# Performance work log

Hardware: AMD Instinct MI355X
Metric: run time of the kernel (lower is better)

## Reference

```python
import math
import jax, jax.numpy as jnp
from jax import lax
import numpy as np

D_MODEL = 2048
BATCH = 4
SEQ = 2048
DEPTH = 4

DA_HEADS = 4
DA_HD = 64
DA_W = DA_HEADS * 2 * DA_HD
SW_HEADS = 8
SW_KV = 2
SW_HD = 64
WINDOW = 128
SW_QW = SW_HEADS * SW_HD
SW_KW = SW_KV * SW_HD
MB_HEADS = 8
MB_HD = 64
MB_W = MB_HEADS * MB_HD
MB_BLOCK = 256
MB_TOPK = 3
MB_CHUNK = 32
Q_BLOCK = 128
N_BUCKETS = 32
MAX_DIST = 128
N_ATT_HEADS = DA_HEADS + SW_HEADS + MB_HEADS
N_BRANCH = 3
IN_W = 3 * DA_W + SW_QW + 2 * SW_KW + 3 * MB_W + N_BRANCH * D_MODEL
D_FF = 5632
CONV_W = 3
EPS = 1e-6


def rmsnorm(x, g):
    xf = x.astype(jnp.float32)
    y = xf * lax.rsqrt(jnp.mean(xf * xf, axis=-1, keepdims=True) + EPS)
    return (y * g.astype(jnp.float32)).astype(x.dtype)


def rel_bucket(dist):
    n = jnp.maximum(dist, 0)
    max_exact = N_BUCKETS // 2
    nf = jnp.maximum(n, 1).astype(jnp.float32)
    large = max_exact + (jnp.log(nf / max_exact) / math.log(MAX_DIST / max_exact)
                         * (N_BUCKETS - max_exact)).astype(jnp.int32)
    large = jnp.minimum(large, N_BUCKETS - 1)
    return jnp.where(n < max_exact, n, large)


def diff_attention(q, k, v, lam, lam_init, subln_g, bias_t):
    B, S = q.shape[0], q.shape[1]
    nb = S // Q_BLOCK
    scale = DA_HD ** -0.5
    qb = jnp.moveaxis(q.reshape(B, nb, Q_BLOCK, DA_HEADS, 2, DA_HD), 1, 0)
    kpos = jnp.arange(S)

    def block(args):
        qi, i = args
        qpos = i * Q_BLOCK + jnp.arange(Q_BLOCK)
        dist = qpos[:, None] - kpos[None, :]
        bias = jnp.take(bias_t, rel_bucket(dist), axis=1)
        logits = jnp.einsum('bqhmd,bkhmd->bhmqk', qi, k).astype(jnp.float32) * scale + bias[None, :, None]
        logits = jnp.where(dist >= 0, logits, -jnp.inf)
        p = jax.nn.softmax(logits, axis=-1)
        attn = p[:, :, 0] - lam * p[:, :, 1]
        return jnp.einsum('bhqk,bkhe->bqhe', attn.astype(v.dtype), v)

    o = lax.map(block, (qb, jnp.arange(nb)))
    o = jnp.moveaxis(o, 0, 1).reshape(B, S, DA_HEADS, 2 * DA_HD)
    o = rmsnorm(o, subln_g) * (1.0 - lam_init)
    return o.reshape(B, S, DA_W)


def sliding_window_attention(q, k, v, sinks, bias_t):
    B, S = q.shape[0], q.shape[1]
    nb = S // Q_BLOCK
    G = SW_HEADS // SW_KV
    scale = SW_HD ** -0.5
    qb = q.reshape(B, nb, Q_BLOCK, SW_KV, G, SW_HD)
    kb = k.reshape(B, nb, Q_BLOCK, SW_KV, SW_HD)
    vb = v.reshape(B, nb, Q_BLOCK, SW_KV, SW_HD)
    shift = lambda t: jnp.concatenate([jnp.zeros_like(t[:, :1]), t[:, :-1]], axis=1)
    kc = jnp.concatenate([shift(kb), kb], axis=2)
    vc = jnp.concatenate([shift(vb), vb], axis=2)
    blk = jnp.arange(nb)[:, None] * Q_BLOCK
    qpos = blk + jnp.arange(Q_BLOCK)[None]
    kpos = blk - Q_BLOCK + jnp.arange(2 * Q_BLOCK)[None]
    dist = qpos[:, :, None] - kpos[:, None, :]
    valid = (dist >= 0) & (dist < WINDOW) & (kpos[:, None, :] >= 0)
    bias = jnp.take(bias_t, rel_bucket(dist), axis=1)
    bias = jnp.moveaxis(bias.reshape(SW_KV, G, nb, Q_BLOCK, 2 * Q_BLOCK), 2, 0)
    logits = jnp.einsum('bnqkgd,bnskd->bnkgqs', qb, kc).astype(jnp.float32) * scale + bias[None]
    logits = jnp.where(valid[None, :, None, None], logits, -jnp.inf)
    sink = jnp.broadcast_to(sinks.astype(jnp.float32).reshape(1, 1, SW_KV, G, 1, 1),
                            logits.shape[:-1] + (1,))
    p = jax.nn.softmax(jnp.concatenate([logits, sink], axis=-1), axis=-1)[..., :-1]
    o = jnp.einsum('bnkgqs,bnskd->bnqkgd', p.astype(vc.dtype), vc)
    return o.reshape(B, S, SW_QW)


def moba_attention(q, k, v, bias_t):
    B, S = q.shape[0], q.shape[1]
    nblk = -(-S // MB_BLOCK)
    Sp = nblk * MB_BLOCK
    padw = ((0, 0), (0, Sp - S), (0, 0), (0, 0))
    q, k, v = [jnp.pad(t, padw).transpose(0, 2, 1, 3) for t in (q, k, v)]
    scale = MB_HD ** -0.5
    kblk = k.reshape(B, MB_HEADS, nblk, MB_BLOCK, MB_HD)
    vblk = v.reshape(B, MB_HEADS, nblk, MB_BLOCK, MB_HD)
    kmean = jnp.mean(kblk.astype(jnp.float32), axis=3)
    own = jnp.arange(Sp) // MB_BLOCK
    gate = jnp.einsum('bhtd,bhnd->bhtn', q.astype(jnp.float32), kmean)
    past = jnp.arange(nblk)[None, :] < own[:, None]
    gate = jnp.where(past, gate, -jnp.inf)
    topk = min(MB_TOPK, nblk)
    _, idx = lax.top_k(gate, topk)

    nch = Sp // MB_CHUNK
    per_blk = MB_BLOCK // MB_CHUNK
    qc = q.reshape(B, MB_HEADS, nch, MB_CHUNK, MB_HD).transpose(2, 0, 1, 3, 4)
    idxc = idx.reshape(B, MB_HEADS, nch, MB_CHUNK, topk).transpose(2, 0, 1, 3, 4)
    bi = jnp.arange(B)[:, None, None, None]
    hi = jnp.arange(MB_HEADS)[None, :, None, None]
    hi5 = hi[..., None]
    s_off = jnp.arange(MB_BLOCK)

    def chunk(args):
        qi, ii, c = args
        qpos = c * MB_CHUNK + jnp.arange(MB_CHUNK)
        ob = c // per_blk
        ks = kblk[bi, hi, ii]
        vs = vblk[bi, hi, ii]
        dist_s = qpos[None, None, :, None, None] - (ii[..., None] * MB_BLOCK + s_off)
        ls = (jnp.einsum('bhcd,bhcjsd->bhcjs', qi, ks).astype(jnp.float32) * scale
              + bias_t[hi5, rel_bucket(dist_s)])
        ls = jnp.where((jnp.arange(topk) < ob)[:, None], ls, -jnp.inf)
        ls = ls.reshape(B, MB_HEADS, MB_CHUNK, topk * MB_BLOCK)
        ko = lax.dynamic_slice_in_dim(k, ob * MB_BLOCK, MB_BLOCK, axis=2)
        vo = lax.dynamic_slice_in_dim(v, ob * MB_BLOCK, MB_BLOCK, axis=2)
        dist_o = qpos[:, None] - (ob * MB_BLOCK + s_off)[None, :]
        lo = (jnp.einsum('bhcd,bhsd->bhcs', qi, ko).astype(jnp.float32) * scale
              + jnp.take(bias_t, rel_bucket(dist_o), axis=1)[None])
        lo = jnp.where(dist_o >= 0, lo, -jnp.inf)
        p = jax.nn.softmax(jnp.concatenate([ls, lo], axis=-1), axis=-1).astype(vs.dtype)
        ps = p[..., :topk * MB_BLOCK].reshape(B, MB_HEADS, MB_CHUNK, topk, MB_BLOCK)
        po = p[..., topk * MB_BLOCK:]
        return (jnp.einsum('bhcjs,bhcjsd->bhcd', ps, vs)
                + jnp.einsum('bhcs,bhsd->bhcd', po, vo))

    o = lax.map(chunk, (qc, idxc, jnp.arange(nch)))
    o = o.transpose(1, 0, 3, 2, 4).reshape(B, Sp, MB_W)
    return o[:, :S]


def conv_ffn(h, w_up, conv_w, conv_b, w_down):
    S = h.shape[1]
    u = h @ w_up
    up = jnp.pad(u, ((0, 0), (CONV_W - 1, 0), (0, 0)))
    c = conv_b
    for i in range(CONV_W):
        c = c + up[:, i:i + S] * conv_w[i]
    gate, val = jnp.split(c, 2, axis=-1)
    return (jax.nn.gelu(gate, approximate=True) * val) @ w_down


def setup_inputs(seed: int = 0) -> dict:
    key = jax.random.key(seed)
    ks = jax.random.split(key, 24)
    f32 = jnp.float32
    nrm = lambda k, shape, s: jax.random.normal(k, shape, f32) * s
    gain = lambda k: 1.0 + nrm(k, (DEPTH, D_MODEL), 0.02)
    return {
        "x": nrm(ks[0], (BATCH, SEQ, D_MODEL), 1.0),
        "rel_bias_table": nrm(ks[1], (N_BUCKETS, N_ATT_HEADS), 0.5),
        "w_in": nrm(ks[2], (DEPTH, D_MODEL, IN_W), D_MODEL ** -0.5),
        "b_gate": nrm(ks[3], (DEPTH, N_BRANCH * D_MODEL), 0.1),
        "lam_q1": nrm(ks[4], (DEPTH, DA_HD), 0.1),
        "lam_k1": nrm(ks[5], (DEPTH, DA_HD), 0.1),
        "lam_q2": nrm(ks[6], (DEPTH, DA_HD), 0.1),
        "lam_k2": nrm(ks[7], (DEPTH, DA_HD), 0.1),
        "diff_subln_g": 1.0 + nrm(ks[8], (DEPTH, 2 * DA_HD), 0.02),
        "sinks": nrm(ks[9], (DEPTH, SW_HEADS), 0.5),
        "w_oa": nrm(ks[10], (DEPTH, DA_W, D_MODEL), DA_W ** -0.5),
        "w_ob": nrm(ks[11], (DEPTH, SW_QW, D_MODEL), SW_QW ** -0.5),
        "w_oc": nrm(ks[12], (DEPTH, MB_W, D_MODEL), MB_W ** -0.5),
        "w_out": nrm(ks[13], (DEPTH, D_MODEL, D_MODEL), D_MODEL ** -0.5),
        "pre_mix_g": gain(ks[14]),
        "post_mix_g": gain(ks[15]),
        "pre_ffn_g": gain(ks[16]),
        "post_ffn_g": gain(ks[17]),
        "w_up": nrm(ks[18], (DEPTH, D_MODEL, 2 * D_FF), D_MODEL ** -0.5),
        "conv_w": nrm(ks[19], (DEPTH, CONV_W, 2 * D_FF), CONV_W ** -0.5),
        "conv_b": nrm(ks[20], (DEPTH, 2 * D_FF), 0.02),
        "w_down": nrm(ks[21], (DEPTH, D_FF, D_MODEL), D_FF ** -0.5),
    }


def reference(x, rel_bias_table, w_in, b_gate, lam_q1, lam_k1, lam_q2, lam_k2, diff_subln_g,
              sinks, w_oa, w_ob, w_oc, w_out, pre_mix_g, post_mix_g, pre_ffn_g, post_ffn_g,
              w_up, conv_w, conv_b, w_down):
    B, S = x.shape[0], x.shape[1]
    tab_t = rel_bias_table.T
    tab_a = tab_t[:DA_HEADS]
    tab_b = tab_t[DA_HEADS:DA_HEADS + SW_HEADS]
    tab_c = tab_t[DA_HEADS + SW_HEADS:]
    cuts = list(np.cumsum([DA_W, DA_W, DA_W, SW_QW, SW_KW, SW_KW, MB_W, MB_W, MB_W]))
    for l in range(DEPTH):
        h = rmsnorm(x, pre_mix_g[l])
        proj = h @ w_in[l]
        qa, ka, va, qb, kb, vb, qc, kc, vc, g = jnp.split(proj, cuts, axis=-1)
        gates = jax.nn.sigmoid((g + b_gate[l]).astype(jnp.float32)).astype(x.dtype)
        ga, gb, gc = jnp.split(gates, N_BRANCH, axis=-1)

        lam_init = 0.8 - 0.6 * math.exp(-0.3 * l)
        lam = (jnp.exp(jnp.sum(lam_q1[l].astype(jnp.float32) * lam_k1[l].astype(jnp.float32)))
               - jnp.exp(jnp.sum(lam_q2[l].astype(jnp.float32) * lam_k2[l].astype(jnp.float32)))
               + lam_init)
        ya = diff_attention(qa.reshape(B, S, DA_HEADS, 2, DA_HD), ka.reshape(B, S, DA_HEADS, 2, DA_HD),
                            va.reshape(B, S, DA_HEADS, 2 * DA_HD), lam, lam_init, diff_subln_g[l], tab_a)
        yb = sliding_window_attention(qb.reshape(B, S, SW_HEADS, SW_HD), kb.reshape(B, S, SW_KV, SW_HD),
                                      vb.reshape(B, S, SW_KV, SW_HD), sinks[l], tab_b)
        yc = moba_attention(qc.reshape(B, S, MB_HEADS, MB_HD), kc.reshape(B, S, MB_HEADS, MB_HD),
                            vc.reshape(B, S, MB_HEADS, MB_HD), tab_c)
        mix = ga * (ya @ w_oa[l]) + gb * (yb @ w_ob[l]) + gc * (yc @ w_oc[l])
        x = x + rmsnorm(mix @ w_out[l], post_mix_g[l])
        h = rmsnorm(x, pre_ffn_g[l])
        x = x + rmsnorm(conv_ffn(h, w_up[l], conv_w[l], conv_b[l], w_down[l]), post_ffn_g[l])
    return x
```

## Files before the change

kernel.hip:

```cpp
#include <hip/hip_runtime.h>
#include <hip/hip_cooperative_groups.h>
#include <cstdio>
#include <cstdint>
namespace cg = cooperative_groups;

#ifndef PH_MASK
#define PH_MASK 511
#endif
#ifndef ATTN_INL
#define ATTN_INL __device__ __forceinline__
#endif
#ifndef KIND_MASK
#define KIND_MASK 7
#endif
#ifndef USE_XCD_BAR
#define USE_XCD_BAR 1
#endif
#ifndef DUP_KIND
#define DUP_KIND 7
#endif
#ifndef N_LAUNCH_MODE
#define N_LAUNCH_MODE 1
#endif

// ... 251 lines not shown
                        res[e] = gelu_t(cgv) * cvv;
                    }
                    u32x2 w; w.x = pk2(res[0], res[1]); w.y = pk2(res[2], res[3]);
                    *(u32x2*)(ACT + (size_t)(u.pm * BM + ai * HALF + wr * 64 + m * 16 + fr) * DFF + ch0 + 4 * n) = w;
                }
            }
        }
    }
};
struct EpiBranch {
    static constexpr bool PERM = true, AFTER_DRAIN = false, KEEP_ACC = true;
    const bf16_t* P; bf16_t* mix;
    DI void operator()(Acc& acc, const Unit& u, int wr, int wc, int fr, int fq) const {
        const int row0 = u.pm * BM + wr * 64 + fr, col0 = u.pn * BM + wc * 32 + 8 * fq;
#pragma unroll
        for (int ai = 0; ai < 2; ++ai) {
            u32x4 ga[4][2], gb[4][2];
#pragma unroll
            for (int m = 0; m < 4; ++m) { const bf16_t* gp = P + (size_t)(row0 + ai * HALF + m * 16) * INW + C_G + u.z * DM + col0;
#pragma unroll
                for (int bj = 0; bj < 2; ++bj) { ga[m][bj] = *(const u32x4*)(gp + bj * HALF); gb[m][bj] = (u.z < 2) ? *(const u32x4*)(gp + DM + bj * HALF) : ga[m][bj]; } }
#pragma unroll
            for (int m = 0; m < 4; ++m) { const size_t row = (size_t)(row0 + ai * HALF + m * 16);
#pragma unroll
                for (int bj = 0; bj < 2; ++bj) {
                    float g[8];
#pragma unroll
                    for (int e = 0; e < 4; ++e) { g[2 * e] = fmaxf(bflo(ga[m][bj][e]), 1e-6f); g[2 * e + 1] = fmaxf(bfhi(ga[m][bj][e]), 1e-6f); }
                    if (u.z < 2) {
#pragma unroll
                        for (int e = 0; e < 4; ++e) { g[2 * e] *= frcp(fmaxf(bflo(gb[m][bj][e]), 1e-6f)); g[2 * e + 1] *= frcp(fmaxf(bfhi(gb[m][bj][e]), 1e-6f)); }
#pragma unroll
                        for (int e = 0; e < 4; ++e) { acc[ai][bj][m][0][e] *= g[e]; acc[ai][bj][m][1][e] *= g[4 + e]; }
                    } else {
                        const f32x4 v0 = acc[ai][bj][m][0], v1 = acc[ai][bj][m][1];
                        u32x4 w; w.x = pk2(v0[0] * g[0], v0[1] * g[1]); w.y = pk2(v0[2] * g[2], v0[3] * g[3]); w.z = pk2(v1[0] * g[4], v1[1] * g[5]); w.w = pk2(v1[2] * g[6], v1[3] * g[7]);
                        *(u32x4*)(mix + row * DM + col0 + bj * HALF) = w;
                    }
                } }
        }
    }
};
struct RowStats {
    float* xbuf;
    unsigned* cnt;
    DI void run(const Acc& v, const Unit& u, int wr, int wc, int fr, int fq, LAS unsigned char* lds, int wid, int lane) const {
        LAS float* Pp = (LAS float*)lds;
        LAS float* S = (LAS float*)(lds + 4096);
#pragma unroll
        for (int ai = 0; ai < 2; ++ai)
#pragma unroll
            for (int m = 0; m < 4; ++m) {
                float q = 0.f;
#pragma unroll
                for (int bj = 0; bj < 2; ++bj)
#pragma unroll
                    for (int n = 0; n < 2; ++n) { const f32x4 x = v[ai][bj][m][n]; q += (x[0] * x[0] + x[1] * x[1]) + (x[2] * x[2] + x[3] * x[3]); }
                q += __shfl_xor(q, 16); q += __shfl_xor(q, 32);
                if (fq == 0) Pp[(ai * HALF + wr * 64 + m * 16 + fr) * 4 + wc] = q;
            }
        asm volatile("s_waitcnt lgkmcnt(0)" ::: "memory"); __builtin_amdgcn_s_barrier(); asm volatile("" ::: "memory");
        const int row = wid * 32 + (lane & 31);
        if (lane < 32) {
            const float t = (Pp[row * 4 + 0] + Pp[row * 4 + 1]) + (Pp[row * 4 + 2] + Pp[row * 4 + 3]);
            __hip_atomic_store(xbuf + (size_t)(u.pm * BM + row) * 8 + u.pn, t, __ATOMIC_RELAXED, __HIP_MEMORY_SCOPE_AGENT);
        }
        asm volatile("s_waitcnt vmcnt(0)" ::: "memory");
        if (lane == 0) __hip_atomic_fetch_add(cnt + 64 * u.pm, 1u, __ATOMIC_RELAXED, __HIP_MEMORY_SCOPE_AGENT);
        if (wid == 0) {
            unsigned spin = 0;
            while ((unsigned)__builtin_amdgcn_readfirstlane(__hip_atomic_load(cnt + 64 * u.pm, __ATOMIC_RELAXED, __HIP_MEMORY_SCOPE_AGENT)) < 64u) { __builtin_amdgcn_s_sleep(1); if (++spin > (1u << 22)) break; }
        }
        asm volatile("s_waitcnt vmcnt(0) lgkmcnt(0)" ::: "memory"); __builtin_amdgcn_s_barrier(); asm volatile("" ::: "memory");
        if (lane < 32) {
            const float* slot = xbuf + (size_t)(u.pm * BM + row) * 8; float t = 0.f;
#pragma unroll
            for (int k = 0; k < 8; ++k) t += __hip_atomic_load(slot + k, __ATOMIC_RELAXED, __HIP_MEMORY_SCOPE_AGENT);
            S[row] = rsqrtf(t * (1.f / DM) + EPS);
        }
        asm volatile("s_waitcnt lgkmcnt(0)" ::: "memory"); __builtin_amdgcn_s_barrier(); asm volatile("" ::: "memory");
    }
};
struct EpiNormRes {
    static constexpr bool PERM = false, AFTER_DRAIN = true, KEEP_ACC = false;
    const float* xin; float* xout; bf16_t* xn; const float* gpost; const float* gpre; RowStats st1, st2;
    DI void operator()(const Acc&, const Unit&, int, int, int, int) const {}
    DI void fused(Acc& acc, const Unit& u, int wr, int wc, int fr, int fq, LAS unsigned char* lds, int wid, int lane) const {
        const LAS float* S = (const LAS float*)(lds + 4096);
        const int col0 = u.pn * BM + wc * 32 + 4 * fq;
        f32x4 pre[4][2][2];
        LAS float* GL = (LAS float*)(lds + 8192);
        { const int t = wid * 64 + lane; if (t < 64) *(LAS f32x4*)(GL + 4 * t) = *(const f32x4*)(gpost + u.pn * BM + 4 * t); else if (t < 128 && xn) *(LAS f32x4*)(GL + 4 * t) = *(const f32x4*)(gpre + u.pn * BM + 4 * (t - 64)); }
        const int lc0 = wc * 32 + 4 * fq;
#pragma unroll
        for (int m = 0; m < 4; ++m) { const size_t off = (size_t)(u.pm * BM + wr * 64 + m * 16 + fr) * DM + col0;
#pragma unroll
            for (int bj = 0; bj < 2; ++bj)
#pragma unroll
                for (int n = 0; n < 2; ++n) pre[m][bj][n] = *(const f32x4*)(xin + off + bj * HALF + n * 16); }
        st1.run(acc, u, wr, wc, fr, fq, lds, wid, lane);
#pragma unroll
        for (int ai = 0; ai < 2; ++ai) {
            if (ai == 1) {
#pragma unroll
                for (int m = 0; m < 4; ++m) { const size_t off = (size_t)(u.pm * BM + HALF + wr * 64 + m * 16 + fr) * DM + col0;
#pragma unroll
                    for (int bj = 0; bj < 2; ++bj)
#pragma unroll
                        for (int n = 0; n < 2; ++n) pre[m][bj][n] = *(const f32x4*)(xin + off + bj * HALF + n * 16); }
            }
#pragma unroll
            for (int m = 0; m < 4; ++m) { const int r = ai * HALF + wr * 64 + m * 16 + fr; const float rs = S[r]; const size_t off = (size_t)(u.pm * BM + r) * DM + col0;
                const LAS float* gl = GL + lc0; asm volatile("" : "+v"(gl));
#pragma unroll
                for (int bj = 0; bj < 2; ++bj)
#pragma unroll
                    for (int n = 0; n < 2; ++n) { const f32x4 gv = *(const LAS f32x4*)(gl + bj * HALF + n * 16); const f32x4 o = pre[m][bj][n] + acc[ai][bj][m][n] * rs * gv; acc[ai][bj][m][n] = o; *(f32x4*)(xout + off + bj * HALF + n * 16) = o; } }
        }
        if (xn) {
            st2.run(acc, u, wr, wc, fr, fq, lds, wid, lane);
#pragma unroll
            for (int ai = 0; ai < 2; ++ai)
#pragma unroll
                for (int m = 0; m < 4; ++m) { const int r = ai * HALF + wr * 64 + m * 16 + fr; const float rs = S[r]; const size_t off = (size_t)(u.pm * BM + r) * DM + col0;
                    const LAS float* gl = GL + 256 + lc0; asm volatile("" : "+v"(gl));
#pragma unroll
                    for (int bj = 0; bj < 2; ++bj)
#pragma unroll
                        for (int n = 0; n < 2; ++n) { const f32x4 gv = *(const LAS f32x4*)(gl + bj * HALF + n * 16); const f32x4 o = acc[ai][bj][m][n] * rs * gv;
                            u32x2 w; w.x = pk2(o[0], o[1]); w.y = pk2(o[2], o[3]); *(u32x2*)(xn + off + bj * HALF + n * 16) = w; } }
        }
    }
};
}

constexpr int KP = 144, VP = 136;
constexpr int AT_EXT = 107520, AT_SEL = 74752, AT_KM = 75776, AT_PARTS = 77824, AT_MISC = 106496;
DI f32x16 mfma32(bf16x8 a, bf16x8 b, f32x16 c) { return __builtin_amdgcn_mfma_f32_32x32x16_bf16(a, b, c, 0, 0, 0); }

template <int DV>
DI void wave_tile(const LAS unsigned char* Kl, const LAS unsigned char* Vl, const LAS float* tbp, const bf16x8 (&qf)[4], f32x16 (&o)[DV / 32], float& m, float& l,
                  int r, int h, bool near, float cadd) {
    f32x16 s[2];
    {
        f32x16 a0, a1;
#pragma unroll
        for (int i = 0; i < 16; ++i) { a0[i] = 0.f; a1[i] = 0.f; }
#pragma unroll
        for (int ks = 0; ks < 4; ++ks) {
            const bf16x8 k0 = *(const LAS bf16x8*)(Kl + r * KP + (16 * ks + 8 * h) * 2), k1 = *(const LAS bf16x8*)(Kl + (32 + r) * KP + (16 * ks + 8 * h) * 2);
            a0 = mfma32(k0, qf[ks], a0); a1 = mfma32(k1, qf[ks], a1);
        }
        s[0] = a0; s[1] = a1;
    }
    float mx = -INFINITY;
    if (near) {
#pragma unroll
        for (int kh = 0; kh < 2; ++kh)
#pragma unroll
            for (int i = 0; i < 16; ++i) {
                const float v = s[kh][i] * SC2 + tbp[59 - (32 * kh + (i & 3) + 8 * (i >> 2))];
                s[kh][i] = v; mx = fmaxf(mx, v);
                if ((i & 7) == 7) __builtin_amdgcn_sched_barrier(0);
            }
    } else {
#pragma unroll
        for (int kh = 0; kh < 2; ++kh)
#pragma unroll
            for (int i = 0; i < 16; ++i) mx = fmaxf(mx, s[kh][i]);
        mx = mx * SC2 + cadd;
    }
    mx = fmaxf(mx, __shfl_xor(mx, 32));
    const float mn = fmaxf(m, mx);
    const float mu = (mn == -INFINITY) ? 0.f : mn;
    if (__ballot(mn > m) != 0ull) {
        const float alpha = fexp2(m - mu);
        l *= alpha;
#pragma unroll
        for (int d = 0; d < DV / 32; ++d) o[d] *= alpha;
    }
    m = mn;
    float ps = 0.f;
    if (near) {
#pragma unroll
        for (int kh = 0; kh < 2; ++kh)
#pragma unroll
            for (int i = 0; i < 16; ++i) { const float p = fexp2(s[kh][i] - mu); s[kh][i] = p; ps += p; }
    } else {
        const float c2 = cadd - mu, sc2v = SC2;
#pragma unroll
        for (int kh = 0; kh < 2; ++kh)
#pragma unroll
            for (int i = 0; i < 16; ++i) { float a_; asm("v_fma_f32 %0, %1, %2, %3" : "=v"(a_) : "v"(s[kh][i]), "v"(sc2v), "v"(c2)); const float p = fexp2(a_); s[kh][i] = p; ps += p; }
    }
    l += ps;
#pragma unroll
    for (int kh = 0; kh < 2; ++kh)
#pragma unroll
        for (int st = 0; st < 2; ++st) {
            u32x4 pw; pw.x = pk2(s[kh][8 * st + 0], s[kh][8 * st + 1]); pw.y = pk2(s[kh][8 * st + 2], s[kh][8 * st + 3]);
            pw.z = pk2(s[kh][8 * st + 4], s[kh][8 * st + 5]); pw.w = pk2(s[kh][8 * st + 6], s[kh][8 * st + 7]);
            const bf16x8 pf = __builtin_bit_cast(bf16x8, pw);
#pragma unroll
            for (int d = 0; d < DV / 32; ++d) {
                const LAS unsigned char* vp = Vl + (32 * d + r) * VP + (32 * kh + 16 * st + 4 * h) * 2;
                const s16x4 lo = *(const LAS s16x4*)vp, hi4 = *(const LAS s16x4*)(vp + 16);
                const bf16x8 vf = __builtin_shufflevector(lo, hi4, 0, 1, 2, 3, 4, 5, 6, 7);
                o[d] = mfma32(vf, pf, o[d]);
            }
            __builtin_amdgcn_sched_barrier(0);
        }
}

struct AttnCtx {
    const bf16_t* Pp; bf16_t* Yp; const float* tabp;
    const float *lq1, *lk1, *lq2, *lk2, *subg, *sinks;
    float lam_init;
};

template <int KIND>
ATTN_INL void attn_unit(int tid, LAS unsigned char* lds, const AttnCtx& C, int b, int hd, int blk) {
    constexpr int DV = KIND == 0 ? 128 : 64, NKB = KIND == 0 ? 2 : 1, NV = DV / 64;
    constexpr int KBB = 64 * KP, STG = NKB * KBB + DV * VP;
    const int lane = tid & 63, r = lane & 31, h = lane >> 5, w = __builtin_amdgcn_readfirstlane(tid >> 6);
    const size_t tokb = (size_t)b * SEQ;
    const bf16_t* Pb = C.Pp + tokb * INW;
    LAS float* ext = (LAS float*)(lds + AT_EXT);
    int qcol, kcol, vcol, ycol, bh, q0, qw0, t0, t1, kbsel = 0;
    if (KIND == 0) { const int mp = w >> 2; qcol = C_QA + hd * 128 + mp * 64; kcol = C_KA + hd * 128; vcol = C_VA + hd * 128; ycol = hd * 128; bh = hd; q0 = blk * 128; qw0 = q0 + 32 * (w & 3); t0 = 0; t1 = 2 * (blk + 1); kbsel = mp; }
    else if (KIND == 1) { qcol = C_QB + hd * 64; kcol = C_KB + (hd >> 2) * 64; vcol = C_VB + (hd >> 2) * 64; ycol = 512 + hd * 64; bh = 4 + hd; q0 = blk * 256; qw0 = q0 + 32 * w; t0 = (q0 >= 128 ? q0 - 128 : 0) / 64; t1 = (q0 + 256) / 64; }
    else { qcol = C_QC + hd * 64; kcol = C_KC + hd * 64; vcol = C_VC + hd * 64; ycol = 1024 + hd * 64; bh = 12 + hd; q0 = blk * 256; qw0 = q0 + 32 * w; t0 = 0; t1 = 4 * (blk + 1); }

    bf16x8 qf[4];
    { const bf16_t* qp = Pb + (size_t)(qw0 + r) * INW + qcol + 8 * h;
#pragma unroll
      for (int ks = 0; ks < 4; ++ks) qf[ks] = *(const bf16x8*)(qp + 16 * ks); }
    __syncthreads();
    if (tid < 320) { const int dist = tid - 96; const int di = dist < 0 ? 0 : (dist > 128 ? 128 : dist);
        const float tv = C.tabp[bh * TABN + di];
        ext[tid] = (dist < 0 || (KIND == 1 && dist >= 128)) ? -INFINITY : tv; ext[320 + tid] = -INFINITY; }
    unsigned selmask = 0xffu;
    if (KIND == 2) {
        const int ob = blk;
        LAS float* parts = (LAS float*)(lds + AT_PARTS);
        LAS float* km = (LAS float*)(lds + AT_KM);
        LAS unsigned char* sel = lds + AT_SEL;
        {
            const int d2 = tid & 31, kp = tid >> 5;
            for (int j = 0; j < ob; j += 2) {
                const bf16_t* kb = Pb + (size_t)(j * 256 + kp * 16) * INW + kcol + 2 * d2;
                const bool two = j + 1 < ob;
                unsigned wa[16], wb[16];
#pragma unroll
                for (int k = 0; k < 16; ++k) { wa[k] = *(const unsigned*)(kb + (size_t)k * INW); wb[k] = two ? *(const unsigned*)(kb + (size_t)(256 + k) * INW) : 0u; }
                float s0 = 0.f, s1 = 0.f, t0 = 0.f, t1 = 0.f;
#pragma unroll
                for (int k = 0; k < 16; ++k) { s0 += bflo(wa[k]); s1 += bfhi(wa[k]); t0 += bflo(wb[k]); t1 += bfhi(wb[k]); }
                parts[(j * 16 + kp) * 64 + 2 * d2] = s0; parts[(j * 16 + kp) * 64 + 2 * d2 + 1] = s1;
                if (two) { parts[((j + 1) * 16 + kp) * 64 + 2 * d2] = t0; parts[((j + 1) * 16 + kp) * 64 + 2 * d2 + 1] = t1; }
            }
        }
        __syncthreads();
        if (tid < ob * 64) { const int j = tid >> 6, d = tid & 63; float s = 0.f;
#pragma unroll
            for (int k = 0; k < 16; ++k) s += parts[(j * 16 + k) * 64 + d];
            km[j * 64 + d] = s * (1.f / 256.f); }
        __syncthreads();
        {
            const int qi = tid >> 1, hf = tid & 1;
            const bf16_t* qp = Pb + (size_t)(q0 + qi) * INW + qcol + 32 * hf;
            float qv[32];
#pragma unroll
            for (int c = 0; c < 4; ++c) { const u32x4 wv = *(const u32x4*)(qp + 8 * c);
                qv[8 * c + 0] = bflo(wv.x); qv[8 * c + 1] = bfhi(wv.x); qv[8 * c + 2] = bflo(wv.y); qv[8 * c + 3] = bfhi(wv.y);
                qv[8 * c + 4] = bflo(wv.z); qv[8 * c + 5] = bfhi(wv.z); qv[8 * c + 6] = bflo(wv.w); qv[8 * c + 7] = bfhi(wv.w); }
            float gt[7];
// ... 259 lines not shown
    unsigned sum, cnt, mine, sp = 0u;
    for (;;) {
        sum = 0u; cnt = 0u; mine = 0u;
#pragma unroll
        for (unsigned j = 0; j < 16; ++j) { const unsigned c = xb_ld(&bar[XB_XCNT(j)]); sum += c; cnt += (c > 0u) ? 1u : 0u; mine = (j == x) ? c : mine; }
        if (sum == G) break;
        __builtin_amdgcn_s_sleep(1);
        if ((++sp & 255u) == 0u) { if (xb_ld(&bar[XB_TMO])) break; if (sp > XB_SPIN_CAP) { atomicAdd(&bar[XB_TMO], 1u); break; } }
    }
    nloc = mine > 0u ? mine : 1u; nx = cnt > 0u ? cnt : 1u;
}
DI void xcd_barrier(const XcdBarrier& b) {
    asm volatile("s_waitcnt vmcnt(0)" ::: "memory");
    __syncthreads();
    if (threadIdx.x == 0) {
        unsigned* bar = b.bar;
        __builtin_amdgcn_s_waitcnt(0);
        unsigned nloc = b.st[0], nx = b.st[1];
        if (nloc == 0u) { xcd_barrier_complete(bar, b.x, nloc, nx); b.st[0] = nloc; b.st[1] = nx; }
        const unsigned old = xb_add(&bar[XB_XSUB(b.x)], 1u);
        const unsigned gen = old / nloc;
        if (old + 1u == (gen + 1u) * nloc) {
            __builtin_amdgcn_fence(__ATOMIC_RELEASE, "agent");
            asm volatile("s_waitcnt vmcnt(0)" ::: "memory");
            const unsigned og = xb_add(&bar[XB_TOP], 1u);
            const unsigned tg = og / nx;
            if (og + 1u == (tg + 1u) * nx) xb_add(&bar[XB_TOPGEN], 1u);
            else XB_SPIN(xb_ld(&bar[XB_TOPGEN]) == tg, bar);
            __builtin_amdgcn_fence(__ATOMIC_ACQUIRE, "agent");
            xb_add(&bar[XB_XGEN(b.x)], 1u);
            asm volatile("s_waitcnt vmcnt(0)" ::: "memory");
        } else {
            XB_SPIN(xb_ld(&bar[XB_XGEN(b.x)]) == gen, bar);
            __builtin_amdgcn_fence(__ATOMIC_ACQUIRE, "agent");
            asm volatile("s_waitcnt vmcnt(0)" ::: "memory");
        }
    }
    __syncthreads();
}

struct Args { const float* in[22]; float* out; unsigned char* ws; int ph_lo, ph_hi; };
#ifndef PROBE_SP
#define PROBE_SP (-1)
#endif
constexpr int SLOTS = 9 + (PROBE_SP >= 0 ? 1 : 0), N_PHASES = 1 + SLOTS * DEPTH;

__global__ void __launch_bounds__(512, 2) fwd_kernel(Args args) {
    extern __shared__ __attribute__((aligned(16))) unsigned char lds_raw[];
    LAS unsigned char* lds = (LAS unsigned char*)lds_raw;
    cg::grid_group grid = cg::this_grid();
    const int G = gridDim.x, bx = blockIdx.x, NGW = G * 8;
    unsigned char* ws = args.ws;
    unsigned* ctl = (unsigned*)(ws + WS_CTL);
#define tabg   ((float*)(ws + WS_TAB))
#define Win_t  ((bf16_t*)(ws + WS_WIN))
#define Wo3_t  ((bf16_t*)(ws + WS_WO3))
#define Wout_t ((bf16_t*)(ws + WS_WOUT))
#define Wup_t  ((bf16_t*)(ws + WS_WUP))
#define Wdn_t  ((bf16_t*)(ws + WS_WDN))
#define XN     ((bf16_t*)(ws + WS_XN))
#define P      ((bf16_t*)(ws + WS_P))
#define Y      ((bf16_t*)(ws + WS_Y))
#define TMP    ((float*)(ws + WS_TMP))
#define MIX    ((bf16_t*)(ws + WS_MIX))
#define U      ((bf16_t*)(ws + WS_U))
#define ACT    ((bf16_t*)(ws + WS_ACT))
    const float* x_in = args.in[0];
    float* xres = args.out;
    constexpr int I_IN = 32 * (INW / 32), I_O = 8 * 64, I_OUT = 32 * 64, I_UP = 32 * (UPW / 32), I_DN = 88 * 64, I_L = I_IN + 3 * I_O + I_OUT + I_UP + I_DN, I_DEFA = 0;
    const bool defer = (G == 256);
#define CONVERT_ITEM(l_, rI_) do { const int l__ = (l_); int r__ = (rI_); LAS float* scr__ = (LAS float*)(lds + wave * 16384); \
        if (r__ < I_IN) { transpose_item(args.in[2] + (size_t)l__ * DM * INW, DM, INW, Win_t + (size_t)l__ * INW * DM, scr__, r__, lane); break; } r__ -= I_IN; \
        if (r__ < 3 * I_O) { const int br__ = r__ / I_O; transpose_item(args.in[10 + br__] + (size_t)l__ * 512 * DM, 512, DM, Wo3_t + (size_t)(l__ * 3 + br__) * DM * 512, scr__, r__ % I_O, lane); break; } r__ -= 3 * I_O; \
        if (r__ < I_OUT) { transpose_item(args.in[13] + (size_t)l__ * DM * DM, DM, DM, Wout_t + (size_t)l__ * DM * DM, scr__, r__, lane); break; } r__ -= I_OUT; \
        if (r__ < I_UP) { transpose_item<true>(args.in[18] + (size_t)l__ * DM * UPW, DM, UPW, Wup_t + (size_t)l__ * UPW * DM, scr__, r__, lane); break; } r__ -= I_UP; \
        transpose_item(args.in[21] + (size_t)l__ * DFF * DM, DFF, DM, Wdn_t + (size_t)l__ * DM * DFF, scr__, r__, lane); } while (0)
    const bool fusedln = (G == 256);
    for (int u = threadIdx.x; u < (LDS_BYTES - 131072) / 4; u += 512) ((LAS unsigned*)(lds + 131072))[u] = 0u;
    __syncthreads();
    XcdBarrier xbar; xbar.bar = ctl + CW_BAR; xbar.x = 0; xbar.st = nullptr;
    if (args.ph_hi - args.ph_lo > 1) xbar = xcd_barrier_post(ctl + CW_BAR, (volatile LAS unsigned*)(lds + 131072 + 320) + 8);
    int nsync = 0;

    for (int ph = args.ph_lo; ph < args.ph_hi; ++ph) {
      const int q_ = ph > 0 ? (ph - 1) % SLOTS : 0;
      const int l = ph > 0 ? (ph - 1) / SLOTS : 0, sp = (PROBE_SP >= 0 && q_ > PROBE_SP) ? q_ - 1 : q_;
      const int rep = (PROBE_SP >= 0 && q_ == PROBE_SP + 1) ? 1 : 0;
      if (ph > 0 && fusedln && (sp == 4 || sp == 8)) continue;
      {
        if (ph > args.ph_lo) { if (nsync == 0 || !USE_XCD_BAR) grid.sync(); else xcd_barrier(xbar); ++nsync; }
        int tid = threadIdx.x; asm volatile("" : "+v"(tid));
        const int lane = tid & 63, wave = __builtin_amdgcn_readfirstlane(tid >> 6), gw = bx * 8 + wave;
        if (ph == 0) {
#if PH_MASK & 1
            if (bx == 0) {
                for (int idx = tid; idx < 20 * 129; idx += 512) { const int hh = idx / 129, d = idx % 129; int bkt;
                    if (d < 16) bkt = d; else { bkt = 16 + (int)(logf((float)d / 16.f) / 2.0794415416798357f * 16.f); bkt = bkt > 31 ? 31 : bkt; }
                    tabg[hh * TABN + d] = args.in[1][bkt * 20 + hh] * LOG2E; }
            }
            for (int it = gw; it < DEPTH * I_L; it += NGW) {
                const int l = it / I_L, rI = it % I_L;
                if (defer && l > 0 && ((rI >= I_IN && rI < I_IN + I_DEFA) || rI >= I_L - I_DN)) continue;
                CONVERT_ITEM(l, rI);
            }
            row_phase(gw, NGW, lane, x_in, nullptr, nullptr, args.in[14], nullptr, XN);
#endif
            continue;
        }
        if (0) {}
#if PH_MASK & 2
        else if (sp == 0) {
            pg8::Gemm g{XN, Win_t + (size_t)l * INW * DM, DM, DM, DM, 0, 0}; pg8::StaticOrder S; S.init(M, INW, G, bx);
            pg8::EpiProj E{P, args.in[3] + (size_t)l * 3 * DM};
            pg8::gemm_phase<pg8::EpiProj, pg8::StaticOrder, true>(tid, lds, g, S, E);
        }
#endif
#if PH_MASK & 4
        else if (sp == 1) {
            AttnCtx C; C.Pp = P; C.Yp = Y; C.tabp = tabg; C.lq1 = args.in[4] + l * 64; C.lk1 = args.in[5] + l * 64; C.lq2 = args.in[6] + l * 64; C.lk2 = args.in[7] + l * 64;
            C.subg = args.in[8] + l * 128; C.sinks = args.in[9] + l * 8; C.lam_init = 0.8f - 0.6f * __expf(-0.3f * (float)l);
            attn_phase(tid, lds, C, ctl + 64 * (1 + l + 8 * rep), rep ? DUP_KIND : 7);
        }
#endif
#if PH_MASK & 8
        else if (sp == 2) {
            pg8::Gemm g{Y, Wo3_t + (size_t)l * 3 * DM * 512, YW, 512, 512, 512, (long)DM * 512}; pg8::BranchOrder S; S.init(M, DM, G, bx);
            pg8::EpiBranch E{P, MIX};
            pg8::gemm_phase<pg8::EpiBranch, pg8::BranchOrder, true>(tid, lds, g, S, E);
        }
#endif
#if PH_MASK & 16
        else if (sp == 3 || sp == 7) {
            pg8::Gemm g = (sp == 3) ? pg8::Gemm{MIX, Wout_t + (size_t)l * DM * DM, DM, DM, DM, 0, 0} : pg8::Gemm{ACT, Wdn_t + (size_t)l * DM * DFF, DFF, DFF, DFF, 0, 0};
            pg8::StaticOrder S; S.init(M, DM, G, bx);
            if (fusedln) {
                const int k = l * 4 + (sp == 3 ? 0 : 2); float* xb = (float*)(ws + WS_XB);
                const pg8::RowStats s1{xb + (size_t)k * M * 8, ctl + CW_SEAM + k * 2048}, s2{xb + (size_t)(k + 1) * M * 8, ctl + CW_SEAM + (k + 1) * 2048};
                const bool more = (sp == 3) || (l + 1 < DEPTH);
                pg8::EpiNormRes E{(sp == 3 && l == 0) ? x_in : xres, xres, more ? XN : nullptr, (sp == 3 ? args.in[15] : args.in[17]) + l * DM,
                                  sp == 3 ? args.in[16] + l * DM : args.in[14] + (l + 1 < DEPTH ? l + 1 : 0) * DM, s1, s2};
                pg8::gemm_phase<pg8::EpiNormRes, pg8::StaticOrder, false>(tid, lds, g, S, E);
            } else {
                pg8::EpiF32 E{TMP};
                pg8::gemm_phase<pg8::EpiF32, pg8::StaticOrder, true>(tid, lds, g, S, E);
            }
        }
#endif
#if PH_MASK & 32
        else if (sp == 4) {
            row_phase(gw, NGW, lane, l == 0 ? x_in : xres, TMP, args.in[15] + l * DM, args.in[16] + l * DM, xres, XN);
        }
#endif
#if PH_MASK & 64
        else if (sp == 5) {
            pg8::Gemm g{XN, Wup_t + (size_t)l * UPW * DM, DM, DM, DM, 0, 0}; pg8::StaticOrder S; S.init(M, UPW, G, bx);
            pg8::EpiUpConv E{ACT, (float*)U, args.in[19] + (size_t)l * 3 * UPW, args.in[20] + (size_t)l * UPW};
            pg8::gemm_phase<pg8::EpiUpConv, pg8::StaticOrder, true>(tid, lds, g, S, E);
            if (defer && l + 1 < DEPTH && bx >= 128) {
                for (int k = (bx - 128) * 8 + wave; k < I_DEFA + I_DN; k += 128 * 8) CONVERT_ITEM(l + 1, k < I_DEFA ? I_IN + k : I_L - I_DN + (k - I_DEFA));
            }
        }
#endif
#if PH_MASK & 128
        else if (sp == 6) {
            conv_fix_phase(bx * 512 + tid, G * 512, (const float*)U, args.in[19] + (size_t)l * 3 * UPW, args.in[20] + (size_t)l * UPW, ACT);
        }
#endif
#if PH_MASK & 256
        else {
            row_phase(gw, NGW, lane, xres, TMP, args.in[17] + l * DM, l + 1 < DEPTH ? args.in[14] + (l + 1) * DM : nullptr, xres, l + 1 < DEPTH ? XN : nullptr);
        }
#endif
      }
// ... 44 lines not shown
```

Measured before the change: 4.769 ms.

## Permute residual-norm epilogue columns, simplify attention tile, fully unroll phase loop

Sets PERM on the residual/norm epilogue so each lane owns eight contiguous columns. This lets the bf16 normalized output go out as one 128-bit store instead of two 64-bit stores. It also restructures the QK MFMA loop per key half, replaces the inline-asm FMA with plain C in the exp path, and, in single-launch mode, fully unrolls the persistent phase loop over a compile-time phase count. The unroll removes runtime phase dispatch but risks code bloat, and correctness depends on the accumulator permutation matching PERM.

```diff
diff --git a/kernel.hip b/kernel.hip
--- a/kernel.hip
+++ b/kernel.hip
@@ -357,22 +357,22 @@
     }
 };
 struct EpiNormRes {
-    static constexpr bool PERM = false, AFTER_DRAIN = true, KEEP_ACC = false;
+    static constexpr bool PERM = true, AFTER_DRAIN = true, KEEP_ACC = false;
     const float* xin; float* xout; bf16_t* xn; const float* gpost; const float* gpre; RowStats st1, st2;
     DI void operator()(const Acc&, const Unit&, int, int, int, int) const {}
     DI void fused(Acc& acc, const Unit& u, int wr, int wc, int fr, int fq, LAS unsigned char* lds, int wid, int lane) const {
         const LAS float* S = (const LAS float*)(lds + 4096);
-        const int col0 = u.pn * BM + wc * 32 + 4 * fq;
+        const int col0 = u.pn * BM + wc * 32 + 8 * fq;
         f32x4 pre[4][2][2];
         LAS float* GL = (LAS float*)(lds + 8192);
         { const int t = wid * 64 + lane; if (t < 64) *(LAS f32x4*)(GL + 4 * t) = *(const f32x4*)(gpost + u.pn * BM + 4 * t); else if (t < 128 && xn) *(LAS f32x4*)(GL + 4 * t) = *(const f32x4*)(gpre + u.pn * BM + 4 * (t - 64)); }
-        const int lc0 = wc * 32 + 4 * fq;
+        const int lc0 = wc * 32 + 8 * fq;
 #pragma unroll
         for (int m = 0; m < 4; ++m) { const size_t off = (size_t)(u.pm * BM + wr * 64 + m * 16 + fr) * DM + col0;
 #pragma unroll
             for (int bj = 0; bj < 2; ++bj)
 #pragma unroll
-                for (int n = 0; n < 2; ++n) pre[m][bj][n] = *(const f32x4*)(xin + off + bj * HALF + n * 16); }
+                for (int n = 0; n < 2; ++n) pre[m][bj][n] = *(const f32x4*)(xin + off + bj * HALF + n * 4); }
         st1.run(acc, u, wr, wc, fr, fq, lds, wid, lane);
 #pragma unroll
         for (int ai = 0; ai < 2; ++ai) {
@@ -382,7 +382,7 @@
 #pragma unroll
                     for (int bj = 0; bj < 2; ++bj)
 #pragma unroll
-                        for (int n = 0; n < 2; ++n) pre[m][bj][n] = *(const f32x4*)(xin + off + bj * HALF + n * 16); }
+                        for (int n = 0; n < 2; ++n) pre[m][bj][n] = *(const f32x4*)(xin + off + bj * HALF + n * 4); }
             }
 #pragma unroll
             for (int m = 0; m < 4; ++m) { const int r = ai * HALF + wr * 64 + m * 16 + fr; const float rs = S[r]; const size_t off = (size_t)(u.pm * BM + r) * DM + col0;
@@ -390,7 +390,7 @@
 #pragma unroll
                 for (int bj = 0; bj < 2; ++bj)
 #pragma unroll
-                    for (int n = 0; n < 2; ++n) { const f32x4 gv = *(const LAS f32x4*)(gl + bj * HALF + n * 16); const f32x4 o = pre[m][bj][n] + acc[ai][bj][m][n] * rs * gv; acc[ai][bj][m][n] = o; *(f32x4*)(xout + off + bj * HALF + n * 16) = o; } }
+                    for (int n = 0; n < 2; ++n) { const f32x4 gv = *(const LAS f32x4*)(gl + bj * HALF + n * 4); const f32x4 o = pre[m][bj][n] + acc[ai][bj][m][n] * rs * gv; acc[ai][bj][m][n] = o; *(f32x4*)(xout + off + bj * HALF + n * 4) = o; } }
         }
         if (xn) {
             st2.run(acc, u, wr, wc, fr, fq, lds, wid, lane);
@@ -401,9 +401,8 @@
                     const LAS float* gl = GL + 256 + lc0; asm volatile("" : "+v"(gl));
 #pragma unroll
                     for (int bj = 0; bj < 2; ++bj)
-#pragma unroll
-                        for (int n = 0; n < 2; ++n) { const f32x4 gv = *(const LAS f32x4*)(gl + bj * HALF + n * 16); const f32x4 o = acc[ai][bj][m][n] * rs * gv;
-                            u32x2 w; w.x = pk2(o[0], o[1]); w.y = pk2(o[2], o[3]); *(u32x2*)(xn + off + bj * HALF + n * 16) = w; } }
+                        { const f32x4 g0 = *(const LAS f32x4*)(gl + bj * HALF), g1 = *(const LAS f32x4*)(gl + bj * HALF + 4); const f32x4 o0 = acc[ai][bj][m][0] * rs * g0, o1 = acc[ai][bj][m][1] * rs * g1;
+                            u32x4 w; w.x = pk2(o0[0], o0[1]); w.y = pk2(o0[2], o0[3]); w.z = pk2(o1[0], o1[1]); w.w = pk2(o1[2], o1[3]); *(u32x4*)(xn + off + bj * HALF) = w; } }
         }
     }
 };
@@ -417,16 +416,14 @@
 DI void wave_tile(const LAS unsigned char* Kl, const LAS unsigned char* Vl, const LAS float* tbp, const bf16x8 (&qf)[4], f32x16 (&o)[DV / 32], float& m, float& l,
                   int r, int h, bool near, float cadd) {
     f32x16 s[2];
-    {
-        f32x16 a0, a1;
-#pragma unroll
-        for (int i = 0; i < 16; ++i) { a0[i] = 0.f; a1[i] = 0.f; }
-#pragma unroll
-        for (int ks = 0; ks < 4; ++ks) {
-            const bf16x8 k0 = *(const LAS bf16x8*)(Kl + r * KP + (16 * ks + 8 * h) * 2), k1 = *(const LAS bf16x8*)(Kl + (32 + r) * KP + (16 * ks + 8 * h) * 2);
-            a0 = mfma32(k0, qf[ks], a0); a1 = mfma32(k1, qf[ks], a1);
-        }
-        s[0] = a0; s[1] = a1;
+#pragma unroll
+    for (int kh = 0; kh < 2; ++kh) {
+        f32x16 a;
+#pragma unroll
+        for (int i = 0; i < 16; ++i) a[i] = 0.f;
+#pragma unroll
+        for (int ks = 0; ks < 4; ++ks) { const bf16x8 kf = *(const LAS bf16x8*)(Kl + (32 * kh + r) * KP + (16 * ks + 8 * h) * 2); a = mfma32(kf, qf[ks], a); }
+        s[kh] = a;
     }
     float mx = -INFINITY;
     if (near) {
@@ -462,11 +459,11 @@
 #pragma unroll
             for (int i = 0; i < 16; ++i) { const float p = fexp2(s[kh][i] - mu); s[kh][i] = p; ps += p; }
     } else {
-        const float c2 = cadd - mu, sc2v = SC2;
+        const float c2 = cadd - mu;
 #pragma unroll
         for (int kh = 0; kh < 2; ++kh)
 #pragma unroll
-            for (int i = 0; i < 16; ++i) { float a_; asm("v_fma_f32 %0, %1, %2, %3" : "=v"(a_) : "v"(s[kh][i]), "v"(sc2v), "v"(c2)); const float p = fexp2(a_); s[kh][i] = p; ps += p; }
+            for (int i = 0; i < 16; ++i) { const float p = fexp2(s[kh][i] * SC2 + c2); s[kh][i] = p; ps += p; }
     }
     l += ps;
 #pragma unroll
@@ -892,13 +889,18 @@
     if (args.ph_hi - args.ph_lo > 1) xbar = xcd_barrier_post(ctl + CW_BAR, (volatile LAS unsigned*)(lds + 131072 + 320) + 8);
     int nsync = 0;
 
+#if N_LAUNCH_MODE == 1
+#pragma clang loop unroll(full)
+    for (int ph = 0; ph < N_PHASES; ++ph) {
+#else
     for (int ph = args.ph_lo; ph < args.ph_hi; ++ph) {
+#endif
       const int q_ = ph > 0 ? (ph - 1) % SLOTS : 0;
       const int l = ph > 0 ? (ph - 1) / SLOTS : 0, sp = (PROBE_SP >= 0 && q_ > PROBE_SP) ? q_ - 1 : q_;
       const int rep = (PROBE_SP >= 0 && q_ == PROBE_SP + 1) ? 1 : 0;
       if (ph > 0 && fusedln && (sp == 4 || sp == 8)) continue;
       {
-        if (ph > args.ph_lo) { if (nsync == 0 || !USE_XCD_BAR) grid.sync(); else xcd_barrier(xbar); ++nsync; }
+        if (ph > (N_LAUNCH_MODE == 1 ? 0 : args.ph_lo)) { if (nsync == 0 || !USE_XCD_BAR) grid.sync(); else xcd_barrier(xbar); ++nsync; }
         int tid = threadIdx.x; asm volatile("" : "+v"(tid));
         const int lane = tid & 63, wave = __builtin_amdgcn_readfirstlane(tid >> 6), gw = bx * 8 + wave;
         if (ph == 0) {
```

New measurement: 4.733 ms (median of 2 runs). No clear change (-0.8%).
